# Kernel optimization log

Hardware: AMD Instinct MI355X
Metric: run time of the kernel (lower is better)

The kernel has to match this reference:

```python
import math
import jax, jax.numpy as jnp
from jax import lax
import numpy as np

D_MODEL = 1024
BATCH = 4
SEQ = 8192
DEPTH = 1

HEAD_DIM = 64
N_HEADS = D_MODEL // HEAD_DIM
H_A = N_HEADS // 2
H_B = N_HEADS - H_A
G_B = 2
R_B = H_B // G_B
BLK_A = 256
TOPK_A = 3
QC_A = 32
CMP_LEN = 32
CMP_STRIDE = 16
CMP_HIDDEN = 256
SEL_BLK = 64
SEL_TOPK = 16
WINDOW = 512
QC_B = 64
N_BUCKETS = 32
MAX_DIST = 128
FFN_HIDDEN = ((8 * D_MODEL // 3 + 255) // 256) * 256
ADA_CHUNKS = 6
PAD_MULT = 256
W_IN_COLS = 3 * H_A * HEAD_DIM + H_B * HEAD_DIM + 6 * G_B * HEAD_DIM + 3 * H_B
NEG = -1e30
BIG = 1e9
EPS = 1e-6


def rmsnorm(x, g):
    xf = x.astype(jnp.float32)
    y = xf * lax.rsqrt(jnp.mean(xf * xf, axis=-1, keepdims=True) + EPS)
    return (y * g.astype(jnp.float32)).astype(x.dtype)


def t5_bucket(dist):
    max_exact = N_BUCKETS // 2
    d = jnp.maximum(dist, 0)
    df = jnp.maximum(d, 1).astype(jnp.float32)
    large = max_exact + (jnp.log(df / max_exact) / math.log(MAX_DIST / max_exact)
                         * (N_BUCKETS - max_exact)).astype(jnp.int32)
    large = jnp.minimum(large, N_BUCKETS - 1)
    return jnp.where(d < max_exact, d, large)


def masked_softmax(logits, mask):
    z = jnp.where(mask, logits.astype(jnp.float32), NEG)
    p = jax.nn.softmax(z, axis=-1)
    return jnp.where(mask, p, 0.0)


def moba_attention(q, k, v, tab):
    B, H, Sp, D = q.shape
    nb = Sp // BLK_A
    n_sel = max(1, min(TOPK_A, nb - 1))
    scale = D ** -0.5
    kb = k.reshape(B, H, nb, BLK_A, D)
    vb = v.reshape(B, H, nb, BLK_A, D)
    kmean = jnp.mean(kb.astype(jnp.float32), axis=3)
    bi = jnp.arange(B)[:, None, None, None]
    hi = jnp.arange(H)[None, :, None, None]
    blk_ids = jnp.arange(nb)
    offs = jnp.arange(BLK_A)
    n_chunks = Sp // QC_A
    q_chunks = q.reshape(B, H, n_chunks, QC_A, D).transpose(2, 0, 1, 3, 4)

    def chunk(args):
        ci, qc = args
        pos_q = ci * QC_A + jnp.arange(QC_A)
        own = (ci * QC_A) // BLK_A
        s = jnp.einsum('bhqd,bhnd->bhqn', qc.astype(jnp.float32), kmean)
        s = jnp.where(blk_ids < own, s, -jnp.inf)
        top_s, top_i = lax.top_k(s, n_sel)
        sel_ok = jnp.isfinite(top_s)
        kg = kb[bi, hi, top_i]
        vg = vb[bi, hi, top_i]
        key_pos = top_i[..., None] * BLK_A + offs
        l_sel = jnp.einsum('bhqd,bhqnkd->bhqnk', qc, kg).astype(jnp.float32) * scale
        l_sel = l_sel + tab[hi[..., None], t5_bucket(pos_q[:, None, None] - key_pos)]
        l_sel = l_sel.reshape(B, H, QC_A, n_sel * BLK_A)
        m_sel = jnp.broadcast_to(sel_ok[..., None], (B, H, QC_A, n_sel, BLK_A)).reshape(B, H, QC_A, n_sel * BLK_A)
        k_own = lax.dynamic_slice_in_dim(k, own * BLK_A, BLK_A, axis=2)
        v_own = lax.dynamic_slice_in_dim(v, own * BLK_A, BLK_A, axis=2)
        own_pos = own * BLK_A + offs
        l_own = jnp.einsum('bhqd,bhkd->bhqk', qc, k_own).astype(jnp.float32) * scale
        l_own = l_own + tab[:, t5_bucket(pos_q[:, None] - own_pos[None, :])]
        m_own = jnp.broadcast_to(own_pos[None, :] <= pos_q[:, None], l_own.shape)
        p = masked_softmax(jnp.concatenate([l_sel, l_own], axis=-1),
                           jnp.concatenate([m_sel, m_own], axis=-1)).astype(v.dtype)
        p_sel, p_own = p[..., :n_sel * BLK_A], p[..., n_sel * BLK_A:]
        return (jnp.einsum('bhqk,bhqkd->bhqd', p_sel, vg.reshape(B, H, QC_A, n_sel * BLK_A, D))
                + jnp.einsum('bhqk,bhkd->bhqd', p_own, v_own))

    out = lax.map(chunk, (jnp.arange(n_chunks), q_chunks))
    return out.transpose(1, 0, 3, 2, 4).reshape(B, Sp, H * D)


def compress(kv, pe, w1, w2):
    B, G, Sp, D = kv.shape
    n_cmp = (Sp - CMP_LEN) // CMP_STRIDE + 1
    idx = jnp.arange(n_cmp)[:, None] * CMP_STRIDE + jnp.arange(CMP_LEN)[None, :]
    blocks = kv[:, :, idx] + pe
    hid = jax.nn.gelu(blocks.reshape(B, G, n_cmp, CMP_LEN * D) @ w1)
    return hid @ w2


def nsa_attention(q, k_cmp, v_cmp, k_sel, v_sel, k_win, v_win, gates, tab):
    B, G, R, Sp, D = q.shape
    scale = D ** -0.5
    n_cmp = k_cmp.shape[2]
    nb = Sp // SEL_BLK
    n_sel = min(SEL_TOPK, nb)
    cmp_end = jnp.arange(n_cmp) * CMP_STRIDE + CMP_LEN - 1
    cs = jnp.arange(n_cmp)[:, None] * CMP_STRIDE
    ss = jnp.arange(nb)[None, :] * SEL_BLK
    overlap = ((cs < ss + SEL_BLK) & (cs + CMP_LEN > ss)).astype(jnp.float32)
    ksb = k_sel.reshape(B, G, nb, SEL_BLK, D)
    vsb = v_sel.reshape(B, G, nb, SEL_BLK, D)
    k_win_p = jnp.pad(k_win, ((0, 0), (0, 0), (WINDOW, 0), (0, 0)))
    v_win_p = jnp.pad(v_win, ((0, 0), (0, 0), (WINDOW, 0), (0, 0)))
    bi = jnp.arange(B)[:, None, None, None]
    gi = jnp.arange(G)[None, :, None, None]
    hb = jnp.arange(H_B).reshape(1, G, R, 1, 1)
    blk_ids = jnp.arange(nb)
    offs = jnp.arange(SEL_BLK)
    win_offs = jnp.arange(WINDOW + QC_B)
    n_chunks = Sp // QC_B
    q_chunks = q.reshape(B, G, R, n_chunks, QC_B, D).transpose(3, 0, 1, 2, 4, 5)
    g_chunks = gates.reshape(B, G, R, n_chunks, QC_B, 3).transpose(3, 0, 1, 2, 4, 5)

    def chunk(args):
        ci, qc, gc = args
        pos_q = ci * QC_B + jnp.arange(QC_B)
        l_c = jnp.einsum('bgrqd,bgnd->bgrqn', qc, k_cmp).astype(jnp.float32) * scale
        p_c = masked_softmax(l_c, cmp_end[None, :] <= pos_q[:, None])
        o_c = jnp.einsum('bgrqn,bgnd->bgrqd', p_c.astype(v_cmp.dtype), v_cmp)
        imp = jnp.einsum('bgrqn,nj->bgqj', p_c, overlap)
        cur = pos_q // SEL_BLK
        ok = blk_ids[None, :] <= cur[:, None]
        forced = (blk_ids[None, :] == 0) | (blk_ids[None, :] == cur[:, None]) | (blk_ids[None, :] == cur[:, None] - 1)
        score = jnp.where(ok, jnp.where(forced, BIG, imp), -jnp.inf)
        top_s, top_i = lax.top_k(score, n_sel)
        sel_ok = jnp.isfinite(top_s)
        kg = ksb[bi, gi, top_i]
        vg = vsb[bi, gi, top_i]
        n_keys = n_sel * SEL_BLK
        key_pos = (top_i[..., None] * SEL_BLK + offs).reshape(B, G, QC_B, n_keys)
        l_s = jnp.einsum('bgrqd,bgqnkd->bgrqnk', qc, kg).reshape(B, G, R, QC_B, n_keys).astype(jnp.float32) * scale
        l_s = l_s + tab[hb, t5_bucket(pos_q[:, None] - key_pos)[:, :, None]]
        m_s = ((key_pos <= pos_q[:, None]) & jnp.repeat(sel_ok, SEL_BLK, axis=-1))[:, :, None]
        p_s = masked_softmax(l_s, m_s).astype(v_sel.dtype)
        o_s = jnp.einsum('bgrqk,bgqkd->bgrqd', p_s, vg.reshape(B, G, QC_B, n_keys, D))
        kw = lax.dynamic_slice_in_dim(k_win_p, ci * QC_B, WINDOW + QC_B, axis=2)
        vw = lax.dynamic_slice_in_dim(v_win_p, ci * QC_B, WINDOW + QC_B, axis=2)
        w_pos = ci * QC_B - WINDOW + win_offs
        dist = pos_q[:, None] - w_pos[None, :]
        m_w = (dist >= 0) & (dist < WINDOW) & (w_pos[None, :] >= 0)
        l_w = jnp.einsum('bgrqd,bgkd->bgrqk', qc, kw).astype(jnp.float32) * scale
        l_w = l_w + tab[:, t5_bucket(dist)].reshape(G, R, QC_B, WINDOW + QC_B)
        p_w = masked_softmax(l_w, m_w).astype(v_win.dtype)
        o_w = jnp.einsum('bgrqk,bgkd->bgrqd', p_w, vw)
        return gc[..., 0:1] * o_c + gc[..., 1:2] * o_s + gc[..., 2:3] * o_w

    out = lax.map(chunk, (jnp.arange(n_chunks), q_chunks, g_chunks))
    return out.transpose(1, 0, 4, 2, 3, 5).reshape(B, Sp, G * R * D)


def setup_inputs(seed: int = 0) -> dict:
    key = jax.random.key(seed)
    ks = jax.random.split(key, 24)
    L, D, DH = DEPTH, D_MODEL, HEAD_DIM

    def nrm(k, shape, s):
        return jax.random.normal(k, shape, jnp.float32) * s

    def gain(k, shape):
        return 1.0 + 0.05 * jax.random.normal(k, shape, jnp.float32)

    return {
        'x': nrm(ks[0], (BATCH, SEQ, D), 1.0),
        'c': nrm(ks[1], (BATCH, D), 1.0),
        'rel_bias': nrm(ks[2], (N_BUCKETS, N_HEADS), 0.5),
        'w_ada': nrm(ks[3], (L, D, ADA_CHUNKS * D), 0.5 * D ** -0.5),
        'b_ada': nrm(ks[4], (L, ADA_CHUNKS * D), 0.01),
        'g_mix': gain(ks[5], (L, D)),
        'w_in': nrm(ks[6], (L, D, W_IN_COLS), D ** -0.5),
        'q_norm_a': gain(ks[7], (L, DH)),
        'k_norm_a': gain(ks[8], (L, DH)),
        'q_norm_b': gain(ks[9], (L, DH)),
        'k_norm_cmp': gain(ks[10], (L, DH)),
        'k_norm_sel': gain(ks[11], (L, DH)),
        'k_norm_win': gain(ks[12], (L, DH)),
        'cmp_pe_k': nrm(ks[13], (L, CMP_LEN, DH), 0.5),
        'cmp_w1_k': nrm(ks[14], (L, CMP_LEN * DH, CMP_HIDDEN), (CMP_LEN * DH) ** -0.5),
        'cmp_w2_k': nrm(ks[15], (L, CMP_HIDDEN, DH), CMP_HIDDEN ** -0.5),
        'cmp_pe_v': nrm(ks[16], (L, CMP_LEN, DH), 0.5),
        'cmp_w1_v': nrm(ks[17], (L, CMP_LEN * DH, CMP_HIDDEN), (CMP_LEN * DH) ** -0.5),
        'cmp_w2_v': nrm(ks[18], (L, CMP_HIDDEN, DH), CMP_HIDDEN ** -0.5),
        'w_out': nrm(ks[19], (L, D, D), D ** -0.5),
        'g_ffn': gain(ks[20], (L, D)),
        'w_gu': nrm(ks[21], (L, D, 2 * FFN_HIDDEN), D ** -0.5),
        'w_down': nrm(ks[22], (L, FFN_HIDDEN, D), FFN_HIDDEN ** -0.5),
    }


def reference(x, c, rel_bias, w_ada, b_ada, g_mix, w_in, q_norm_a, k_norm_a, q_norm_b,
              k_norm_cmp, k_norm_sel, k_norm_win, cmp_pe_k, cmp_w1_k, cmp_w2_k,
              cmp_pe_v, cmp_w1_v, cmp_w2_v, w_out, g_ffn, w_gu, w_down):
    B, S, D = x.shape
    DH = HEAD_DIM
    Sp = -(-S // PAD_MULT) * PAD_MULT
    tab = rel_bias.T
    tab_a, tab_b = tab[:H_A], tab[H_A:]
    sizes = [H_A * DH] * 3 + [H_B * DH] + [G_B * DH] * 6 + [3 * H_B]
    split_at = [int(v) for v in np.cumsum(sizes)[:-1]]

    def heads_a(t):
        return t.reshape(B, Sp, H_A, DH).transpose(0, 2, 1, 3)

    def kv_heads(t):
        return t.reshape(B, Sp, G_B, DH).transpose(0, 2, 1, 3)

    for l in range(DEPTH):
        mod = jax.nn.silu(c) @ w_ada[l] + b_ada[l]
        sh_m, sc_m, gt_m, sh_f, sc_f, gt_f = jnp.split(mod, ADA_CHUNKS, axis=-1)
        h = rmsnorm(x, g_mix[l]) * (1.0 + sc_m[:, None]) + sh_m[:, None]
        h = jnp.pad(h, ((0, 0), (0, Sp - S), (0, 0)))
        proj = h @ w_in[l]
        qa, ka, va, qb, kc, vc, ksl, vsl, kwn, vwn, gl = jnp.split(proj, split_at, axis=-1)
        qa = rmsnorm(heads_a(qa), q_norm_a[l])
        ka = rmsnorm(heads_a(ka), k_norm_a[l])
        o_a = moba_attention(qa, ka, heads_a(va), tab_a)
        qb = rmsnorm(qb.reshape(B, Sp, G_B, R_B, DH).transpose(0, 2, 3, 1, 4), q_norm_b[l])
        k_cmp = rmsnorm(compress(kv_heads(kc), cmp_pe_k[l], cmp_w1_k[l], cmp_w2_k[l]), k_norm_cmp[l])
        v_cmp = compress(kv_heads(vc), cmp_pe_v[l], cmp_w1_v[l], cmp_w2_v[l])
# ... rest of the reference not shown
```

## Files before the change

kernel.hip:

```cpp
#include <hip/hip_runtime.h>
#include <hip/hip_cooperative_groups.h>
#include <cstdint>
#include <cstdio>
namespace cg = cooperative_groups;
#define HYBRID 0
namespace pg8 {
#define PG8_LAS __attribute__((address_space(3)))
typedef unsigned short bf16_t;
typedef short bf16x8 __attribute__((ext_vector_type(8)));
typedef float f32x4 __attribute__((ext_vector_type(4)));
typedef unsigned u32x4 __attribute__((ext_vector_type(4)));
constexpr int BM = 256, BK = 64, HALF = 128, HTB = HALF * BK * 2  , STAGE_BYTES = 8 * HTB, NXCD = 8, WGM = 8;

__host__ __device__ __forceinline__ int lds_byte(int r, int c) { const int st = (r >> 4) * 2 + (c >> 5), rr = r & 15, cc = c & 31, ob = rr * 64 + cc * 2; return st * 1024 + (ob ^ (((ob >> 9) & 1) << 5)); }
__host__ __device__ __forceinline__ void stage_rc(int b, int& R, int& C) { const int st = b / 1024, sb = b % 1024, swz = sb ^ (((sb >> 9) & 1) << 5); R = (st >> 1) * 16 + swz / 64; C = (st & 1) * 32 + (swz % 64) / 2; }
__host__ __device__ __forceinline__ int perm32(int rho) { const int n = rho >> 4, i = rho & 15; return 8 * (i >> 2) + 4 * n + (i & 3); }

struct Unit { int pm, pn; };
struct Gemm { const bf16_t* A; const bf16_t* Bt; int M, N, K; };

struct StaticOrder {
    int nM, nN, nwg, G, c;
    __host__ __device__ void init(int M, int N, int G_, int c_) { nM = M / BM; nN = N / BM; nwg = nM * nN; G = G_; c = c_; }
    __host__ __device__ bool next(int i, Unit& u) const {
// ... 283 lines not shown
#define GAS __attribute__((address_space(1)))
#define LAS __attribute__((address_space(3)))
typedef unsigned short bf16;
typedef unsigned v4u __attribute__((ext_vector_type(4)));
typedef float f32x4 __attribute__((ext_vector_type(4)));
#define LDS_WAIT() asm volatile("s_waitcnt lgkmcnt(0)" ::: "memory")
#define VM_WAIT() asm volatile("s_waitcnt vmcnt(0)" ::: "memory")
__device__ __forceinline__ unsigned f2bf(float f) { unsigned u = __builtin_bit_cast(unsigned, f); return (u + 0x7fffu + ((u >> 16) & 1u)) >> 16; }
__device__ __forceinline__ unsigned pk2(float lo, float hi) { return f2bf(lo) | (f2bf(hi) << 16); }
__device__ __forceinline__ float bf2f(bf16 v) { return __builtin_bit_cast(float, (unsigned)v << 16); }
__device__ __forceinline__ float wave_sum(float v) {
#pragma unroll
    for (int o = 1; o < 64; o <<= 1) v += __shfl_xor(v, o);
    return v;
}
struct Args { const float* in[23]; float* out; unsigned char* ws; int ph_lo, ph_hi, flags, pad; };
struct Frame { LAS unsigned char* lds; int tid, lane, wave, vcu, G; };

struct MapId { __device__ __forceinline__ size_t off(int n, int k, int K) const { return (size_t)n * K + k; } };
struct MapWin { __device__ __forceinline__ size_t off(int n, int k, int K) const { const int s = n >> 6, d = n & 63; return (size_t)(256 * (s >> 2) + 128 * (d >> 5) + 32 * (s & 3) + (d & 31)) * K + k; } };
struct MapWgu { __device__ __forceinline__ size_t off(int n, int k, int K) const { const int up = n >= FF, hdn = up ? n - FF : n; return (size_t)(256 * (hdn >> 7) + 128 * up + (hdn & 127)) * K + k; } };
struct MapFrag { __device__ __forceinline__ size_t off(int n, int k, int K) const { return ((size_t)((k >> 4) * 8 + (n >> 5)) * 64 + ((k >> 3) & 1) * 32 + (n & 31)) * 8 + (k & 7); } };
template <class Map>
__device__ __forceinline__ void transpose_item(const float* __restrict__ W, int K, int N, bf16* WT, LAS float* scr, int item, int lane, const Map& map) {
    const int nblk = (N + 63) / 64, kb = item / nblk, nb = item % nblk, k0 = 64 * kb, n0 = 64 * nb;
    const int nc = n0 + 4 * (lane & 15); const bool nin = nc < N;
    f32x4 v[16];
#pragma unroll
    for (int i = 0; i < 16; ++i) { const int kk = 4 * i + (lane >> 4); v[i] = nin ? *(const GAS f32x4*)(W + (size_t)(k0 + kk) * N + nc) : (f32x4){0.f, 0.f, 0.f, 0.f}; }
#pragma unroll
    for (int i = 0; i < 16; ++i) { const int kk = 4 * i + (lane >> 4); LAS float* d = scr + (4 * (lane & 15)) * 68 + kk; d[0] = v[i][0]; d[68] = v[i][1]; d[136] = v[i][2]; d[204] = v[i][3]; }
// ... 31 lines not shown
        for (int i = 0; i < 8; ++i) { const int idx = F.lane + 64 * i, bb = idx >> 7, kk = idx & 127; scr[kk * 4 + bb] = silu_acc(c[bb * DM + ks * 128 + kk]); }
        LDS_WAIT(); asm volatile("" ::: "memory");
#pragma unroll 8
        for (int k = 0; k < 128; ++k) { const float w = w_ada[(size_t)(ks * 128 + k) * 6144 + n]; const f32x4 sv = *(const LAS f32x4*)(scr + 4 * k);
            acc0 += sv[0] * w; acc1 += sv[1] * w; acc2 += sv[2] * w; acc3 += sv[3] * w; }
        LDS_WAIT(); asm volatile("" ::: "memory");
        float* o = modp + (size_t)ks * 4 * 6144 + n; o[0] = acc0; o[6144] = acc1; o[2 * 6144] = acc2; o[3 * 6144] = acc3; }
    float* cbp = (float*)(ws + WS_CBP);
    for (int t = NGW / 2 - 1 - gw; t >= 0 && t < 256; t += NGW) { const int kv = t & 1, cg_ = (t >> 1) & 3, ic = t >> 3; const int n = cg_ * 64 + F.lane;
        const float* pe = kv ? a.in[16] : a.in[13]; const float* w1 = kv ? a.in[17] : a.in[14]; float acc = 0.f;
#pragma unroll 8
        for (int i = ic * 64; i < ic * 64 + 64; ++i) acc += pe[i] * w1[(size_t)i * 256 + n];
        cbp[(ic * 2 + kv) * 256 + n] = acc; }
}
__device__ __forceinline__ void norm_rows(Frame& F, const float* in, const f32x4 (&gs)[4], const f32x4 (&sh)[4], bf16* out) {
#pragma unroll 4
    for (int i = 0; i < 16; ++i) { const int row = F.vcu * 128 + F.wave * 16 + i;
        const GAS f32x4* xr = (const GAS f32x4*)(in + (size_t)row * DM) + F.lane;
        f32x4 v[4]; float ss = 0.f;
#pragma unroll
        for (int j = 0; j < 4; ++j) { v[j] = xr[64 * j]; ss += (v[j].x * v[j].x + v[j].y * v[j].y) + (v[j].z * v[j].z + v[j].w * v[j].w); }
        const float rs = rsqrtf(wave_sum(ss) * (1.f / DM) + 1e-6f);
        GAS unsigned long long* o8 = (GAS unsigned long long*)(out + (size_t)row * DM) + F.lane;
#pragma unroll
        for (int j = 0; j < 4; ++j) { const f32x4 y = v[j] * rs * gs[j] + sh[j]; o8[64 * j] = (unsigned long long)pk2(y.x, y.y) | ((unsigned long long)pk2(y.z, y.w) << 32); } }
}
__device__ __forceinline__ void phase_prologue_b(Frame& F, const Args& a) {
    unsigned char* ws = a.ws; const float* modp = (const float*)(ws + WS_MODP); const float* b_ada = a.in[4];
    if (F.wave == 0 && F.vcu < 96) { const int n = F.vcu * 64 + F.lane; float* mod = (float*)(ws + WS_MOD);
        for (int b = 0; b < 4; ++b) { float s = 0.f;
#pragma unroll
            for (int ks = 0; ks < 8; ++ks) s += modp[((size_t)ks * 4 + b) * 6144 + n];
            mod[b * 6144 + n] = s + b_ada[n]; } }
    const int b = F.vcu >> 6; const float* g = a.in[5];
    f32x4 gs[4], sh[4];
#pragma unroll
    for (int j = 0; j < 4; ++j) { const int c0 = 4 * F.lane + 256 * j; f32x4 s0 = {0.f, 0.f, 0.f, 0.f}, s1 = {0.f, 0.f, 0.f, 0.f};
#pragma unroll
        for (int ks = 0; ks < 8; ++ks) { s0 += *(const f32x4*)(modp + ((size_t)ks * 4 + b) * 6144 + c0); s1 += *(const f32x4*)(modp + ((size_t)ks * 4 + b) * 6144 + DM + c0); }
        s0 += *(const f32x4*)(b_ada + c0); s1 += *(const f32x4*)(b_ada + DM + c0);
// ... 100 lines not shown
#define ATT_ABL 0
#endif
#ifndef ATT_STAGGER
#define ATT_STAGGER 0
#endif
#ifndef ATT_SLEEP
#define ATT_SLEEP 24
#endif
namespace ATT_NS {
using bf16x8 = __attribute__((ext_vector_type(8))) short;
using s16x4 = __attribute__((ext_vector_type(4))) short;
using f32x16 = __attribute__((ext_vector_type(16))) float;
using u32x4 = __attribute__((ext_vector_type(4))) unsigned;
typedef LAS const char* lds_cptr;
typedef short v4i16_t __attribute__((ext_vector_type(4)));
constexpr int SLOT = 16384, NSLOT = 4, LDS_OST = 65536, LDS_LUT = 98304, LDS_IMP = 100352, LDS_SELM = 133120, LDS_MISC = 134144, LDS_WSF = 134400, LDS_ATT_END = 136448;
constexpr float LOG2E = 1.4426950408889634f;
#define MFMA32(a, b, c) __builtin_amdgcn_mfma_f32_32x32x16_bf16(a, b, c, 0, 0, 0)
#define ATT_WAIT_BAR(N) asm volatile("s_waitcnt vmcnt(" #N ") lgkmcnt(0)\n\ts_barrier" ::: "memory")
__device__ __forceinline__ void glds16(const void* gsrc, unsigned lds_dst) { unsigned keep;
    asm volatile("s_mov_b32 %0, m0\n\ts_mov_b32 m0, %2\n\ts_nop 0\n\tglobal_load_lds_dwordx4 %1, off\n\ts_mov_b32 m0, %0" : "=&s"(keep) : "v"(gsrc), "s"(lds_dst) : "memory"); }
typedef float f32x2_t __attribute__((ext_vector_type(2))); typedef __bf16 bf16x2_t __attribute__((ext_vector_type(2)));
__device__ __forceinline__ unsigned cvtpk(float lo, float hi) { f32x2_t v = {lo, hi}; bf16x2_t b = __builtin_convertvector(v, bf16x2_t); return __builtin_bit_cast(unsigned, b); }
__device__ __forceinline__ s16x4 vtr(lds_cptr p) { return __builtin_bit_cast(s16x4, __builtin_amdgcn_ds_read_tr16_b64_v4i16((LAS v4i16_t*)p)); }
__device__ __forceinline__ int t5_bucket(int d) {
    if (d < 16) return d;
    int b = 16;
    b += (d >= 19); b += (d >= 21); b += (d >= 24); b += (d >= 27); b += (d >= 31); b += (d >= 35); b += (d >= 40); b += (d >= 46);
    b += (d >= 52); b += (d >= 59); b += (d >= 67); b += (d >= 77); b += (d >= 87); b += (d >= 99); b += (d >= 113);
    return b;
}
// ... 196 lines not shown
    for (int task = vcu * 8 + wid; task < 8192; task += G * 8) { const int w = task & 7, i = (task >> 3) & 31, bh = task >> 8; const int qpos = 256 * i + 32 * w + r32;
        const bf16* QA = P.qkv + ((size_t)bh * SEQ) * 64;
        bf16x8 qr[4];
#pragma unroll
        for (int d0 = 0; d0 < 4; ++d0) qr[d0] = *(const bf16x8*)(QA + (size_t)qpos * 64 + d0 * 16 + hi * 8);
        const unsigned m = moba_gate32(P, bh >> 3, bh & 7, i, qr, r32, hi);
        if (hi == 0) P.selg[(size_t)bh * SEQ + qpos] = m; }
}
__device__ __forceinline__ void moba_lut(const Ctx& c, const AttnPtrs& P, int h) {
    LAS float* lut = (LAS float*)(c.lds + LDS_LUT);
    if (threadIdx.x < 115) lut[threadIdx.x] = (threadIdx.x == 0) ? -INFINITY : (P.rel_bias[t5_bucket(threadIdx.x - 1) * 16 + h] - P.rel_bias[31 * 16 + h]) * LOG2E;
}
__device__ __forceinline__ void moba_past_item(const Ctx& c, const AttnPtrs& P, int b, int h, int j) {
    const int bh = b * 8 + h, tid = threadIdx.x;
    const bf16* QA = P.qkv + ((size_t)bh * SEQ) * 64; const bf16* KA = QA + QKV_BIG + (size_t)256 * j * 64; const bf16* VA = QA + 2 * QKV_BIG + (size_t)256 * j * 64;
    moba_lut(c, P, h);
    const LAS float* lut = (const LAS float*)(c.lds + LDS_LUT);
    { const int lane = fresh_lane(); const unsigned lds0 = (unsigned)(uintptr_t)c.lds;
      const bf16* ks = KA + ((8 * c.wid + (lane >> 3)) * 64 + (((lane & 7) ^ (((8 * c.wid + (lane >> 3)) >> 1) & 7)) << 3)); const bf16* vs = VA + ((16 * (c.wid & 3) + (lane >> 2)) * 64 + (c.wid >> 2) * 32 + (lane & 3) * 8);
#pragma unroll
      for (int tt = 0; tt < 4; ++tt) { glds16(ks + tt * 4096, (unsigned)__builtin_amdgcn_readfirstlane(lds0 + c.wid * 1024 + tt * SLOT)); glds16(vs + tt * 4096, (unsigned)__builtin_amdgcn_readfirstlane(lds0 + 8192 + c.wid * 1024 + tt * SLOT)); } }
    LAS unsigned short* list = (LAS unsigned short*)(c.lds + LDS_IMP);
    LAS unsigned* wcnt = (LAS unsigned*)(c.lds + LDS_MISC) + 8;
    const unsigned* sg = P.selg + (size_t)bh * SEQ;
    if (tid < 256) list[tid] = (unsigned short)((256 * j + tid) | (3 << 13));
    int total = 256;
    for (int base = (j + 1) * 256; base < SEQ; base += 512) {
        const int q = base + tid; const unsigned m = (q < SEQ) ? sg[q] : 0u; const bool sel = (m >> j) & 1u;
        const unsigned long long bal = __ballot(sel);
        if ((tid & 63) == 0) wcnt[c.wid] = (unsigned)__popcll(bal);
        asm volatile("s_waitcnt vmcnt(0) lgkmcnt(0)\n\ts_barrier" ::: "memory");
        int off = total, tot = 0;
#pragma unroll
        for (int w = 0; w < 8; ++w) { const int v = (int)wcnt[w]; off += (w < c.wid) ? v : 0; tot += v; }
        if (sel) list[off + __popcll(bal & ((1ull << (tid & 63)) - 1ull))] = (unsigned short)(q | (__popc(m & ((1u << j) - 1u)) << 13));
        total += tot;
        asm volatile("s_waitcnt lgkmcnt(0)\n\ts_barrier" ::: "memory");
    }
    total = __builtin_amdgcn_readfirstlane(total);
    { const int npad = (32 - (total & 31)) & 31; if (tid < npad) list[total + tid] = 0xFFFFu; }
    const int nchunks = (total + 31) >> 5;
    asm volatile("s_waitcnt vmcnt(0) lgkmcnt(0)\n\ts_barrier" ::: "memory");
    for (int ch = c.wid; ch < nchunks; ch += 8) {
        const int lane = fresh_lane(), r32 = lane & 31, hi = lane >> 5;
        const lds_cptr kp0 = (lds_cptr)c.lds + r32 * 128;
        const lds_cptr vp0 = (lds_cptr)c.lds + 8192 + ((lane >> 4) & 1) * 32 + (lane & 3) * 8 + (4 * hi + ((lane & 15) >> 2)) * 64;
        const unsigned e = list[32 * ch + r32]; const bool valid = e != 0xFFFFu; const int q = valid ? (int)(e & 0x1FFFu) : SEQ - 1;
        bf16x8 qr[4];
#pragma unroll
        for (int d0 = 0; d0 < 4; ++d0) qr[d0] = *(const bf16x8*)(QA + (size_t)q * 64 + d0 * 16 + hi * 8);
// ... 35 lines not shown
            a1 += (f32x4){__uint_as_float(pv.z << 16), __uint_as_float(pv.z & 0xffff0000u), __uint_as_float(pv.w << 16), __uint_as_float(pv.w & 0xffff0000u)}; }
        const float inv = 1.f / Lt; a0 *= inv; a1 *= inv;
        const u32x4 w = {cvtpk(a0[0], a0[1]), cvtpk(a0[2], a0[3]), cvtpk(a1[0], a1[1]), cvtpk(a1[2], a1[3])};
        *(u32x4*)(P.mix + (size_t)tok * DM + h * 64 + chn * 8) = w; }
}

__device__ __forceinline__ void nsa_item(const Ctx& c, const AttnPtrs& P, int b, int g, int ci, int flags = 0) {
    const int ql = 8 * c.wid + (c.r32 >> 2), rh = c.r32 & 3, qpos = 64 * ci + ql, hb = 4 * g + rh;
    const int qw0 = 64 * ci + 8 * c.wid;
    const bf16* QB = P.qkv + 3 * QKV_BIG + ((size_t)(b * 8 + hb) * SEQ) * 64;
    const bf16* KS = P.qkv + 4 * QKV_BIG + 2 * QKV_SMALL + ((size_t)(b * 2 + g) * SEQ) * 64; const bf16* VS = KS + QKV_SMALL; const bf16* KW = KS + 2 * QKV_SMALL; const bf16* VW = KS + 3 * QKV_SMALL;
    const bf16* KC = P.kcmp + (size_t)(b * 2 + g) * 512 * 64; const bf16* VC = P.vcmp + (size_t)(b * 2 + g) * 512 * 64;
    bf16x8 qr[4];
#pragma unroll
    for (int d0 = 0; d0 < 4; ++d0) qr[d0] = *(const bf16x8*)(QB + (size_t)qpos * 64 + d0 * 16 + c.hi * 8);
    const float* gp = P.gates + ((size_t)b * SEQ + qpos) * 24 + hb * 3; float g0 = gp[0], g1 = gp[1], g2 = gp[2];
    asm volatile("" : "+v"(qr[0]), "+v"(qr[1]), "+v"(qr[2]), "+v"(qr[3]), "+v"(g0), "+v"(g1), "+v"(g2));
    LAS float* lutall = (LAS float*)(c.lds + LDS_LUT);
    if (threadIdx.x < 460) { const int hh = threadIdx.x / 115, d = threadIdx.x % 115; lutall[hh * 128 + d] = (d == 0) ? -INFINITY : (P.rel_bias[t5_bucket(d - 1) * 16 + 8 + 4 * g + hh] - P.rel_bias[31 * 16 + 8 + 4 * g + hh]) * LOG2E; }
    const LAS float* lut = lutall + rh * 128;
    LAS float* imp = (LAS float*)(c.lds + LDS_IMP);
    LAS unsigned* selm = (LAS unsigned*)(c.lds + LDS_SELM);
    f32x16 o[2]; float l_reg; float fr[16];
    LAS float* park = (LAS float*)(c.lds + LDS_OST) + c.wid * 1024 + c.lane;
    LAS float* park1 = (LAS float*)(c.lds + LDS_IMP) + c.wid * 1024 + c.lane;
    const int nct = (4 * ci + 3 + 63) >> 6;
    const int nlim = (qpos >= 31) ? ((qpos - 31) >> 4) : -1;
    l_reg = 0.f;
    if (!(flags & 16)) run_stream<false>(c, KC, VC, 0, nct,
        [&](int t, lds_cptr kp, f32x16& s0, f32x16& s1) { qk_tile(s0, s1, kp, qr); },
        [&](int t, lds_cptr vp, f32x16& s0, f32x16& s1) { hook_cmp(s0, s1, nlim - 64 * t - 4 * c.hi, 0.f); l_reg += rowsum32(s0, s1); });
    const float Lc = pair_sum(l_reg); const float cbn = Lc > 0.f ? -__builtin_amdgcn_logf(Lc) : -INFINITY;
    o[0] = f32x16{}; o[1] = f32x16{};
    {
        float carry = 0.f;
        if (!(flags & 32)) run_stream<true>(c, KC, VC, 0, nct,
          [&](int t, lds_cptr kp, f32x16& s0, f32x16& s1) { qk_tile(s0, s1, kp, qr); },
          [&](int t, lds_cptr vp, f32x16& s0, f32x16& s1) {
            hook_cmp(s0, s1, nlim - 64 * t - 4 * c.hi, cbn);
#pragma unroll
            for (int half = 0; half < 2; ++half) {
                float g4[4], e[4];
#pragma unroll
                for (int a = 0; a < 4; ++a) { const float x0 = half ? s1[4 * a] : s0[4 * a], x1 = half ? s1[4 * a + 1] : s0[4 * a + 1], x2 = half ? s1[4 * a + 2] : s0[4 * a + 2], x3 = half ? s1[4 * a + 3] : s0[4 * a + 3];
                    float gs = (x0 + x1) + (x2 + x3), es = x3;
                    gs += __shfl_xor(gs, 1); gs += __shfl_xor(gs, 2); es += __shfl_xor(es, 1); es += __shfl_xor(es, 2);
                    g4[a] = gs; e[a] = es; }
                float x[4];
#pragma unroll
                for (int a = 0; a < 4; ++a) { auto rr = __builtin_amdgcn_permlane32_swap(__float_as_uint(e[a]), __float_as_uint(e[a]), false, false); x[a] = __uint_as_float(c.hi ? rr[0] : rr[1]); }
                const int jb = 16 * t + 8 * half;
                float iv[4];
                if (c.hi) {
#pragma unroll
                    for (int a = 0; a < 4; ++a) iv[a] = g4[a] + x[a]; }
                else { iv[0] = g4[0] + carry; iv[1] = g4[1] + x[0]; iv[2] = g4[2] + x[1]; iv[3] = g4[3] + x[2]; carry = x[3]; }
                if (rh == 0) {
#pragma unroll
                    for (int a = 0; a < 4; ++a) imp[ql * 128 + jb + 2 * a + c.hi] = iv[a]; }
            }
            pv_tile<false>(o, vp, s0, s1, 0u);
        });
    }
    {
        asm volatile("s_waitcnt lgkmcnt(0)\n\ts_barrier" ::: "memory");
        const int qq = 8 * c.wid + (c.lane >> 3), cc = c.lane & 7;
        unsigned m0 = 0u, m1 = 0u, m2w = 0u, m3 = 0u;
        if (ci <= 15) { m0 = (ci == 31) ? 0xffffffffu : ((2u << ci) - 1u); }
        else {
            float v[16];
#pragma unroll
            for (int k = 0; k < 16; ++k) { const int j = cc + 8 * k; v[k] = (j >= 1 && j <= ci - 2) ? imp[qq * 128 + j] : -INFINITY; }
            for (int it = 0; it < 13; ++it) {
                float m = v[0]; int jb = cc;
#pragma unroll
                for (int k = 1; k < 16; ++k) if (v[k] > m) { m = v[k]; jb = cc + 8 * k; }
#pragma unroll
                for (int sft = 1; sft < 8; sft <<= 1) { const float mo = __shfl_xor(m, sft); const int jo = __shfl_xor(jb, sft); if (mo > m || (mo == m && jo < jb)) { m = mo; jb = jo; } }
                if (m > -INFINITY) { const unsigned bit = 1u << (jb & 31); const int wsel = jb >> 5;
                    m0 |= (wsel == 0) ? bit : 0u; m1 |= (wsel == 1) ? bit : 0u; m2w |= (wsel == 2) ? bit : 0u; m3 |= (wsel == 3) ? bit : 0u;
#pragma unroll
                    for (int k = 0; k < 16; ++k) if (cc + 8 * k == jb) v[k] = -INFINITY; }
            }
            m0 |= 1u;
#pragma unroll
            for (int z = 0; z < 2; ++z) { const int jf = ci - z; const unsigned bit = 1u << (jf & 31); const int wsel = jf >> 5;
                m0 |= (wsel == 0) ? bit : 0u; m1 |= (wsel == 1) ? bit : 0u; m2w |= (wsel == 2) ? bit : 0u; m3 |= (wsel == 3) ? bit : 0u; }
        }
        if (cc == 0) { selm[qq * 4 + 0] = m0; selm[qq * 4 + 1] = m1; selm[qq * 4 + 2] = m2w; selm[qq * 4 + 3] = m3; }
        asm volatile("s_waitcnt lgkmcnt(0)\n\ts_barrier" ::: "memory");
    }
    row_factors(c, g0, fr);
#pragma unroll
    for (int r = 0; r < 16; ++r) { park[r * 64] = o[0][r] * fr[r]; park1[r * 64] = o[1][r] * fr[r]; }
    {
        const unsigned w0 = selm[ql * 4 + 0], w1 = selm[ql * 4 + 1], w2 = selm[ql * 4 + 2], w3 = selm[ql * 4 + 3];
        o[0] = f32x16{}; o[1] = f32x16{}; l_reg = 0.f;
        auto sel_pred = [&](int t) -> bool { const unsigned wsel = (t < 32) ? w0 : (t < 64) ? w1 : (t < 96) ? w2 : w3; return (wsel >> (t & 31)) & 1u; };
        auto sel_one = [&](int t, lds_cptr kp, lds_cptr vp) { const bool pred = sel_pred(t); if (!__any(pred)) return; const int key0 = 64 * t;
            f32x16 s0, s1; qk_tile(s0, s1, kp, qr);
            if (qw0 - key0 - 63 >= 113) { hook_exp(s0, s1); const float rs = rowsum32(s0, s1); l_reg += pred ? rs : 0.f;
                if (__all(pred)) pv_tile<false>(o, vp, s0, s1, 0u); else pv_tile<true>(o, vp, s0, s1, pred ? 0xffffffffu : 0u); }
            else { hook_near(s0, s1, qpos - key0 - 4 * c.hi, lut); const float rs = rowsum32(s0, s1); l_reg += pred ? rs : 0.f;
                if (__all(pred)) pv_tile<false>(o, vp, s0, s1, 0u); else pv_tile<true>(o, vp, s0, s1, pred ? 0xffffffffu : 0u); } };
        if (!(flags & 4)) run_stream_pairs(c, KS, VS, 0, ci + 1, sel_one,
            [&](int t, lds_cptr kpA, lds_cptr vpA, lds_cptr kpB, lds_cptr vpB) {
                if (qw0 - 64 * (t + 1) - 63 >= 113) {
// ... 27 lines not shown
                pv_tile<false>(o, vp, s0, s1, 0u); });
        const float Lw = pair_sum(l_reg);
        row_factors(c, g2 / Lw, fr);
#pragma unroll
        for (int r = 0; r < 16; ++r) { o[0][r] = park[r * 64] + o[0][r] * fr[r]; o[1][r] = park1[r * 64] + o[1][r] * fr[r]; }
        asm volatile("s_waitcnt lgkmcnt(0)" ::: "memory");
    }
    bf16* dst = P.mix + ((size_t)b * SEQ + 64 * ci + 8 * c.wid) * DM + 512 + g * 256;
    store_rows(c, o, dst, [](int row) { return (size_t)(row >> 2) * DM + (row & 3) * 64; });
    asm volatile("s_waitcnt lgkmcnt(0)\n\ts_barrier" ::: "memory");
}

__device__ __forceinline__ void attn_phase(LAS unsigned char* lds, const AttnPtrs& P, unsigned* qcounter, int flags) {
    Ctx c = make_ctx(lds, threadIdx.x);
    LAS unsigned* misc = (LAS unsigned*)(c.lds + LDS_MISC);
    for (;;) {
        if (threadIdx.x == 0) misc[0] = __hip_atomic_fetch_add(qcounter, 1u, __ATOMIC_RELAXED, __HIP_MEMORY_SCOPE_AGENT);
        asm volatile("s_waitcnt vmcnt(0) lgkmcnt(0)\n\ts_barrier" ::: "memory");
        const unsigned k = misc[0];
        asm volatile("s_waitcnt lgkmcnt(0)\n\ts_barrier" ::: "memory");
        if (k >= 2048u) break;
        const bool is_mp = k >= 512u && k < 1536u;
        if (flags & (is_mp ? 2 : 1)) continue;
        if (k < 512u) { const int s_ = 127 - (int)(k >> 3), bg = k & 7; nsa_item(c, P, bg >> 1, bg & 1, s_, flags); }
        else if (k < 1536u) { const int kk = (int)k - 512, j = kk >> 5, bh = kk & 31; moba_past_item(c, P, bh >> 3, bh & 7, j); }
        else { const int kk = (int)k - 1536; const int s_ = 63 - (kk >> 3), bg = kk & 7; nsa_item(c, P, bg >> 1, bg & 1, s_, flags); }
    }
}
#undef MFMA32
#undef ATT_WAIT_BAR
// ... 65 lines not shown
#define SEAM(k) do { if (IN(k) && IN((k) + 1)) { if ((k) == 0) grid.sync(); else xcd_barrier(xbar); } } while (0)
    if (IN(0)) { phase_prologue_a(F, a); } SEAM(0);
    if (IN(1)) { phase_prologue_b(F, a); } SEAM(1);
    if (IN(2)) {
        pg8::Gemm g{(const pg8::bf16_t*)(ws + WS_H), (const pg8::bf16_t*)(ws + WS_WIN), TOK, NIN_PAD, DM}; pg8::StaticOrder S; S.init(TOK, NIN_PAD, F.G, (int)blockIdx.x);
        pg8::EpiInProj E{(pg8::bf16_t*)(ws + WS_QKV), (float*)(ws + WS_GATES), (float*)(ws + WS_KMP), a.in[7], a.in[8], a.in[9], a.in[11], a.in[12]};
        pg8::gemm_phase<pg8::EpiInProj, pg8::StaticOrder, true, true>(F.lds, g, S, E);
    } SEAM(2);
    if (IN(3)) {
        att::moba_gate_phase(P, F.vcu, F.G, F.tid);
        for (int unit = F.vcu; unit < 256; unit += F.G)
            cmpr::compress_unit(F.lds, unit, (const bf16*)(ws + WS_QKV), (const bf16*)(ws + WS_W1K), (const bf16*)(ws + WS_W1V), (const bf16*)(ws + WS_W2K), (const bf16*)(ws + WS_W2V),
                                (const float*)(ws + WS_CBP), a.in[10], (bf16*)(ws + WS_KCMP), (bf16*)(ws + WS_VCMP));
    } SEAM(3);
    if (IN(4)) {
                att::attn_phase(F.lds, P, (unsigned*)(ws + WS_CTL) + 64, a.flags);
    } SEAM(4);
    if (IN(5)) { att::moba_merge_pass(P, F.vcu, F.G, F.tid); } SEAM(5);
    if (IN(6)) {
        pg8::Gemm g{(const pg8::bf16_t*)(ws + WS_MIX), (const pg8::bf16_t*)(ws + WS_WOUT), TOK, DM, DM}; pg8::StaticOrder S; S.init(TOK, DM, F.G, (int)blockIdx.x);
        pg8::EpiOutProj E{a.in[0], a.out, (const float*)(ws + WS_MOD) + 2 * DM};
        pg8::gemm_phase<pg8::EpiOutProj, pg8::StaticOrder, true, true>(F.lds, g, S, E);
    } SEAM(6);
    if (IN(7)) { phase_norm2(F, a); } SEAM(7);
    if (IN(8)) {
        pg8::Gemm g{(const pg8::bf16_t*)(ws + WS_H), (const pg8::bf16_t*)(ws + WS_WGU), TOK, 2 * FF, DM}; pg8::StaticOrder S; S.init(TOK, 2 * FF, F.G, (int)blockIdx.x);
        pg8::EpiGateUp E{(pg8::bf16_t*)(ws + WS_ACT)};
        pg8::gemm_phase<pg8::EpiGateUp, pg8::StaticOrder, true, true>(F.lds, g, S, E);
    } SEAM(8);
    if (IN(9)) {
        pg8::Gemm g{(const pg8::bf16_t*)(ws + WS_ACT), (const pg8::bf16_t*)(ws + WS_WDN), TOK, DM, FF}; pg8::StaticOrder S; S.init(TOK, DM, F.G, (int)blockIdx.x);
        pg8::EpiDown E{a.out, (const float*)(ws + WS_MOD) + 5 * DM};
        pg8::gemm_phase<pg8::EpiDown, pg8::StaticOrder, true, true>(F.lds, g, S, E);
    }
#undef IN
#undef SEAM
}

static void launch_phases(const Args& base, int lo, int hi, int grid, hipStream_t stream, int flags = 0) {
    Args a = base; a.ph_lo = lo; a.ph_hi = hi; a.flags = flags;
    if (hi - lo > 1) { void* args[] = {&a}; (void)hipLaunchCooperativeKernel((const void*)mk_fwd, dim3(grid), dim3(NTHREADS), args, LDS_BYTES, stream); }
    else hipLaunchKernelGGL(mk_fwd, dim3(grid), dim3(NTHREADS), LDS_BYTES, stream, a);
}
extern "C" void kernel_launch(void* const* d_in, const int* in_sizes, int n_in, void* d_out, int out_size, void* d_ws, size_t ws_size, hipStream_t stream) {
    static int grid = 0;
    if (grid == 0) {
        int dev = 0, cus = 0, per_cu = 0;
        if (n_in != 23 || ws_size < 480 * MiB || hipGetDevice(&dev) != hipSuccess || hipDeviceGetAttribute(&cus, hipDeviceAttributeMultiprocessorCount, dev) != hipSuccess) { grid = -1; return; }
        if (hipFuncSetAttribute((const void*)mk_fwd, hipFuncAttributeMaxDynamicSharedMemorySize, LDS_BYTES) != hipSuccess) { grid = -1; return; }
        if (hipOccupancyMaxActiveBlocksPerMultiprocessor(&per_cu, (const void*)mk_fwd, NTHREADS, LDS_BYTES) != hipSuccess || per_cu < 1) { grid = -1; return; }
        grid = cus;
    }
    if (grid < 0) return;
    (void)hipMemsetAsync((char*)d_ws + WS_CTL, 0, CTL_ZERO_BYTES, stream);
    Args a{};
// ... 34 lines not shown
```

Measured before the change: 1.668 ms.

## Fuse NSA compressed two-pass softmax into one pass and hoist bias LUTs

The NSA compressed branch drops its separate first pass that computed the softmax normaliser. It accumulates unnormalised probabilities and the row sum in a single stream and applies 1/L afterwards, both to the block-importance scores (now stored as per-head bf16 tables) and to the output through the gate factor. The T5 bias LUT for all 16 heads is built once per workgroup at the start of the attention phase instead of per item. Two smaller changes vectorise the MoBA selection-list build with uint4 loads and four ballots, and batch four rows per iteration in the RMSNorm routine. Debug flags are removed. Storing importance in bf16 and deferring normalisation can change top-k block selection when scores are close, and the extra LUT region uses more LDS.

```diff
diff --git a/kernel.hip b/kernel.hip
--- a/kernel.hip
+++ b/kernel.hip
@@ -321,7 +321,7 @@
     for (int o = 1; o < 64; o <<= 1) v += __shfl_xor(v, o);
     return v;
 }
-struct Args { const float* in[23]; float* out; unsigned char* ws; int ph_lo, ph_hi, flags, pad; };
+struct Args { const float* in[23]; float* out; unsigned char* ws; int ph_lo, ph_hi; };
 struct Frame { LAS unsigned char* lds; int tid, lane, wave, vcu, G; };
 
 struct MapId { __device__ __forceinline__ size_t off(int n, int k, int K) const { return (size_t)n * K + k; } };
@@ -383,16 +383,27 @@
         cbp[(ic * 2 + kv) * 256 + n] = acc; }
 }
 __device__ __forceinline__ void norm_rows(Frame& F, const float* in, const f32x4 (&gs)[4], const f32x4 (&sh)[4], bf16* out) {
-#pragma unroll 4
-    for (int i = 0; i < 16; ++i) { const int row = F.vcu * 128 + F.wave * 16 + i;
-        const GAS f32x4* xr = (const GAS f32x4*)(in + (size_t)row * DM) + F.lane;
-        f32x4 v[4]; float ss = 0.f;
-#pragma unroll
-        for (int j = 0; j < 4; ++j) { v[j] = xr[64 * j]; ss += (v[j].x * v[j].x + v[j].y * v[j].y) + (v[j].z * v[j].z + v[j].w * v[j].w); }
-        const float rs = rsqrtf(wave_sum(ss) * (1.f / DM) + 1e-6f);
-        GAS unsigned long long* o8 = (GAS unsigned long long*)(out + (size_t)row * DM) + F.lane;
-#pragma unroll
-        for (int j = 0; j < 4; ++j) { const f32x4 y = v[j] * rs * gs[j] + sh[j]; o8[64 * j] = (unsigned long long)pk2(y.x, y.y) | ((unsigned long long)pk2(y.z, y.w) << 32); } }
+    for (int i0 = 0; i0 < 16; i0 += 4) {
+        f32x4 v[4][4]; float ss[4];
+#pragma unroll
+        for (int r = 0; r < 4; ++r) { const int row = F.vcu * 128 + F.wave * 16 + i0 + r; const GAS f32x4* xr = (const GAS f32x4*)(in + (size_t)row * DM) + F.lane;
+#pragma unroll
+            for (int j = 0; j < 4; ++j) v[r][j] = xr[64 * j]; }
+#pragma unroll
+        for (int r = 0; r < 4; ++r) { float s = 0.f;
+#pragma unroll
+            for (int j = 0; j < 4; ++j) s += (v[r][j].x * v[r][j].x + v[r][j].y * v[r][j].y) + (v[r][j].z * v[r][j].z + v[r][j].w * v[r][j].w);
+            ss[r] = s; }
+#pragma unroll
+        for (int o_ = 1; o_ < 64; o_ <<= 1) {
+#pragma unroll
+            for (int r = 0; r < 4; ++r) ss[r] += __shfl_xor(ss[r], o_); }
+#pragma unroll
+        for (int r = 0; r < 4; ++r) { const int row = F.vcu * 128 + F.wave * 16 + i0 + r; const float rs = rsqrtf(ss[r] * (1.f / DM) + 1e-6f);
+            GAS unsigned long long* o8 = (GAS unsigned long long*)(out + (size_t)row * DM) + F.lane;
+#pragma unroll
+            for (int j = 0; j < 4; ++j) { const f32x4 y = v[r][j] * rs * gs[j] + sh[j]; o8[64 * j] = (unsigned long long)pk2(y.x, y.y) | ((unsigned long long)pk2(y.z, y.w) << 32); } }
+    }
 }
 __device__ __forceinline__ void phase_prologue_b(Frame& F, const Args& a) {
     unsigned char* ws = a.ws; const float* modp = (const float*)(ws + WS_MODP); const float* b_ada = a.in[4];
@@ -523,7 +534,7 @@
 using u32x4 = __attribute__((ext_vector_type(4))) unsigned;
 typedef LAS const char* lds_cptr;
 typedef short v4i16_t __attribute__((ext_vector_type(4)));
-constexpr int SLOT = 16384, NSLOT = 4, LDS_OST = 65536, LDS_LUT = 98304, LDS_IMP = 100352, LDS_SELM = 133120, LDS_MISC = 134144, LDS_WSF = 134400, LDS_ATT_END = 136448;
+constexpr int SLOT = 16384, NSLOT = 4, LDS_OST = 65536, LDS_LUT = 98304, LDS_IMP = 100352, LDS_SELM = 133120, LDS_MISC = 134144, LDS_WSF = 134400, LDS_LUTG = 136448  , LDS_ATT_END = 144640;
 constexpr float LOG2E = 1.4426950408889634f;
 #define MFMA32(a, b, c) __builtin_amdgcn_mfma_f32_32x32x16_bf16(a, b, c, 0, 0, 0)
 #define ATT_WAIT_BAR(N) asm volatile("s_waitcnt vmcnt(" #N ") lgkmcnt(0)\n\ts_barrier" ::: "memory")
@@ -750,8 +761,7 @@
 __device__ __forceinline__ void moba_past_item(const Ctx& c, const AttnPtrs& P, int b, int h, int j) {
     const int bh = b * 8 + h, tid = threadIdx.x;
     const bf16* QA = P.qkv + ((size_t)bh * SEQ) * 64; const bf16* KA = QA + QKV_BIG + (size_t)256 * j * 64; const bf16* VA = QA + 2 * QKV_BIG + (size_t)256 * j * 64;
-    moba_lut(c, P, h);
-    const LAS float* lut = (const LAS float*)(c.lds + LDS_LUT);
+    const LAS float* lut = (const LAS float*)(c.lds + LDS_LUTG) + h * 128;
     { const int lane = fresh_lane(); const unsigned lds0 = (unsigned)(uintptr_t)c.lds;
       const bf16* ks = KA + ((8 * c.wid + (lane >> 3)) * 64 + (((lane & 7) ^ (((8 * c.wid + (lane >> 3)) >> 1) & 7)) << 3)); const bf16* vs = VA + ((16 * (c.wid & 3) + (lane >> 2)) * 64 + (c.wid >> 2) * 32 + (lane & 3) * 8);
 #pragma unroll
@@ -761,15 +771,20 @@
     const unsigned* sg = P.selg + (size_t)bh * SEQ;
     if (tid < 256) list[tid] = (unsigned short)((256 * j + tid) | (3 << 13));
     int total = 256;
-    for (int base = (j + 1) * 256; base < SEQ; base += 512) {
-        const int q = base + tid; const unsigned m = (q < SEQ) ? sg[q] : 0u; const bool sel = (m >> j) & 1u;
-        const unsigned long long bal = __ballot(sel);
-        if ((tid & 63) == 0) wcnt[c.wid] = (unsigned)__popcll(bal);
+    for (int base = (j + 1) * 256; base < SEQ; base += 2048) {
+        const int q0 = base + 4 * tid; uint4 m4 = make_uint4(0u, 0u, 0u, 0u); if (q0 < SEQ) m4 = *(const uint4*)(sg + q0);
+        const unsigned long long b0 = __ballot((m4.x >> j) & 1u), b1 = __ballot((m4.y >> j) & 1u), b2 = __ballot((m4.z >> j) & 1u), b3 = __ballot((m4.w >> j) & 1u);
+        const int c0 = (int)__popcll(b0), c1 = (int)__popcll(b1), c2 = (int)__popcll(b2), c3 = (int)__popcll(b3);
+        if ((tid & 63) == 0) wcnt[c.wid] = (unsigned)(c0 + c1 + c2 + c3);
         asm volatile("s_waitcnt vmcnt(0) lgkmcnt(0)\n\ts_barrier" ::: "memory");
         int off = total, tot = 0;
 #pragma unroll
         for (int w = 0; w < 8; ++w) { const int v = (int)wcnt[w]; off += (w < c.wid) ? v : 0; tot += v; }
-        if (sel) list[off + __popcll(bal & ((1ull << (tid & 63)) - 1ull))] = (unsigned short)(q | (__popc(m & ((1u << j) - 1u)) << 13));
+        const unsigned long long below = (1ull << (tid & 63)) - 1ull; const unsigned lowj = (1u << j) - 1u;
+        if ((m4.x >> j) & 1u) list[off + __popcll(b0 & below)] = (unsigned short)((q0 + 0) | (__popc(m4.x & lowj) << 13)); off += c0;
+        if ((m4.y >> j) & 1u) list[off + __popcll(b1 & below)] = (unsigned short)((q0 + 1) | (__popc(m4.y & lowj) << 13)); off += c1;
+        if ((m4.z >> j) & 1u) list[off + __popcll(b2 & below)] = (unsigned short)((q0 + 2) | (__popc(m4.z & lowj) << 13)); off += c2;
+        if ((m4.w >> j) & 1u) list[off + __popcll(b3 & below)] = (unsigned short)((q0 + 3) | (__popc(m4.w & lowj) << 13));
         total += tot;
         asm volatile("s_waitcnt lgkmcnt(0)\n\ts_barrier" ::: "memory");
     }
@@ -835,11 +850,8 @@
     bf16x8 qr[4];
 #pragma unroll
     for (int d0 = 0; d0 < 4; ++d0) qr[d0] = *(const bf16x8*)(QB + (size_t)qpos * 64 + d0 * 16 + c.hi * 8);
-    const float* gp = P.gates + ((size_t)b * SEQ + qpos) * 24 + hb * 3; float g0 = gp[0], g1 = gp[1], g2 = gp[2];
-    asm volatile("" : "+v"(qr[0]), "+v"(qr[1]), "+v"(qr[2]), "+v"(qr[3]), "+v"(g0), "+v"(g1), "+v"(g2));
-    LAS float* lutall = (LAS float*)(c.lds + LDS_LUT);
-    if (threadIdx.x < 460) { const int hh = threadIdx.x / 115, d = threadIdx.x % 115; lutall[hh * 128 + d] = (d == 0) ? -INFINITY : (P.rel_bias[t5_bucket(d - 1) * 16 + 8 + 4 * g + hh] - P.rel_bias[31 * 16 + 8 + 4 * g + hh]) * LOG2E; }
-    const LAS float* lut = lutall + rh * 128;
+    asm volatile("" : "+v"(qr[0]), "+v"(qr[1]), "+v"(qr[2]), "+v"(qr[3]));
+    const LAS float* lut = (const LAS float*)(c.lds + LDS_LUTG) + (8 + hb) * 128;
     LAS float* imp = (LAS float*)(c.lds + LDS_IMP);
     LAS unsigned* selm = (LAS unsigned*)(c.lds + LDS_SELM);
     f32x16 o[2]; float l_reg; float fr[16];
@@ -847,26 +859,21 @@
     LAS float* park1 = (LAS float*)(c.lds + LDS_IMP) + c.wid * 1024 + c.lane;
     const int nct = (4 * ci + 3 + 63) >> 6;
     const int nlim = (qpos >= 31) ? ((qpos - 31) >> 4) : -1;
-    l_reg = 0.f;
-    if (!(flags & 16)) run_stream<false>(c, KC, VC, 0, nct,
-        [&](int t, lds_cptr kp, f32x16& s0, f32x16& s1) { qk_tile(s0, s1, kp, qr); },
-        [&](int t, lds_cptr vp, f32x16& s0, f32x16& s1) { hook_cmp(s0, s1, nlim - 64 * t - 4 * c.hi, 0.f); l_reg += rowsum32(s0, s1); });
-    const float Lc = pair_sum(l_reg); const float cbn = Lc > 0.f ? -__builtin_amdgcn_logf(Lc) : -INFINITY;
-    o[0] = f32x16{}; o[1] = f32x16{};
+    LAS bf16* impt = (LAS bf16*)(c.lds + ((rh & 2) ? LDS_IMP : LDS_OST)) + ((rh & 1) * 64 + ql) * 128;
+    l_reg = 0.f; o[0] = f32x16{}; o[1] = f32x16{};
     {
         float carry = 0.f;
-        if (!(flags & 32)) run_stream<true>(c, KC, VC, 0, nct,
+        run_stream<true>(c, KC, VC, 0, nct,
           [&](int t, lds_cptr kp, f32x16& s0, f32x16& s1) { qk_tile(s0, s1, kp, qr); },
           [&](int t, lds_cptr vp, f32x16& s0, f32x16& s1) {
-            hook_cmp(s0, s1, nlim - 64 * t - 4 * c.hi, cbn);
+            hook_cmp(s0, s1, nlim - 64 * t - 4 * c.hi, 0.f);
+            l_reg += rowsum32(s0, s1);
 #pragma unroll
             for (int half = 0; half < 2; ++half) {
                 float g4[4], e[4];
 #pragma unroll
                 for (int a = 0; a < 4; ++a) { const float x0 = half ? s1[4 * a] : s0[4 * a], x1 = half ? s1[4 * a + 1] : s0[4 * a + 1], x2 = half ? s1[4 * a + 2] : s0[4 * a + 2], x3 = half ? s1[4 * a + 3] : s0[4 * a + 3];
-                    float gs = (x0 + x1) + (x2 + x3), es = x3;
-                    gs += __shfl_xor(gs, 1); gs += __shfl_xor(gs, 2); es += __shfl_xor(es, 1); es += __shfl_xor(es, 2);
-                    g4[a] = gs; e[a] = es; }
+                    g4[a] = (x0 + x1) + (x2 + x3); e[a] = x3; }
                 float x[4];
 #pragma unroll
                 for (int a = 0; a < 4; ++a) { auto rr = __builtin_amdgcn_permlane32_swap(__float_as_uint(e[a]), __float_as_uint(e[a]), false, false); x[a] = __uint_as_float(c.hi ? rr[0] : rr[1]); }
@@ -876,13 +883,14 @@
 #pragma unroll
                     for (int a = 0; a < 4; ++a) iv[a] = g4[a] + x[a]; }
                 else { iv[0] = g4[0] + carry; iv[1] = g4[1] + x[0]; iv[2] = g4[2] + x[1]; iv[3] = g4[3] + x[2]; carry = x[3]; }
-                if (rh == 0) {
-#pragma unroll
-                    for (int a = 0; a < 4; ++a) imp[ql * 128 + jb + 2 * a + c.hi] = iv[a]; }
+#pragma unroll
+                for (int a = 0; a < 4; ++a) impt[jb + 2 * a + c.hi] = (bf16)f2bf(iv[a]);
             }
             pv_tile<false>(o, vp, s0, s1, 0u);
         });
     }
+    const float Lc = pair_sum(l_reg); const float invLc = Lc > 0.f ? 1.f / Lc : 0.f;
+    { LAS float* wsfw = (LAS float*)(c.lds + LDS_WSF) + c.wid * 64; if (c.hi == 0) wsfw[32 + c.r32] = invLc; }
     {
         asm volatile("s_waitcnt lgkmcnt(0)\n\ts_barrier" ::: "memory");
         const int qq = 8 * c.wid + (c.lane >> 3), cc = c.lane & 7;
@@ -890,8 +898,12 @@
         if (ci <= 15) { m0 = (ci == 31) ? 0xffffffffu : ((2u << ci) - 1u); }
         else {
             float v[16];
-#pragma unroll
-            for (int k = 0; k < 16; ++k) { const int j = cc + 8 * k; v[k] = (j >= 1 && j <= ci - 2) ? imp[qq * 128 + j] : -INFINITY; }
+            const LAS float* il = (const LAS float*)(c.lds + LDS_WSF) + c.wid * 64 + 32 + 4 * (c.lane >> 3);
+            const float i0 = il[0], i1 = il[1], i2 = il[2], i3 = il[3];
+            const LAS bf16* ta = (const LAS bf16*)(c.lds + LDS_OST) + qq * 128; const LAS bf16* tb = (const LAS bf16*)(c.lds + LDS_IMP) + qq * 128;
+#pragma unroll
+            for (int k = 0; k < 16; ++k) { const int j = cc + 8 * k;
+                v[k] = (j >= 1 && j <= ci - 2) ? (bf2f(ta[j]) * i0 + bf2f(ta[64 * 128 + j]) * i1) + (bf2f(tb[j]) * i2 + bf2f(tb[64 * 128 + j]) * i3) : -INFINITY; }
             for (int it = 0; it < 13; ++it) {
                 float m = v[0]; int jb = cc;
 #pragma unroll
@@ -911,7 +923,9 @@
         if (cc == 0) { selm[qq * 4 + 0] = m0; selm[qq * 4 + 1] = m1; selm[qq * 4 + 2] = m2w; selm[qq * 4 + 3] = m3; }
         asm volatile("s_waitcnt lgkmcnt(0)\n\ts_barrier" ::: "memory");
     }
-    row_factors(c, g0, fr);
+    const float* gp = P.gates + ((size_t)b * SEQ + qpos) * 24 + hb * 3; float g0 = gp[0], g1 = gp[1], g2 = gp[2];
+    asm volatile("" : "+v"(g0), "+v"(g1), "+v"(g2));
+    row_factors(c, g0 * invLc, fr);
 #pragma unroll
     for (int r = 0; r < 16; ++r) { park[r * 64] = o[0][r] * fr[r]; park1[r * 64] = o[1][r] * fr[r]; }
     {
@@ -969,6 +983,10 @@
 __device__ __forceinline__ void attn_phase(LAS unsigned char* lds, const AttnPtrs& P, unsigned* qcounter, int flags) {
     Ctx c = make_ctx(lds, threadIdx.x);
     LAS unsigned* misc = (LAS unsigned*)(c.lds + LDS_MISC);
+    { LAS float* lutg = (LAS float*)(c.lds + LDS_LUTG);
+      for (int idx = threadIdx.x; idx < 16 * 115; idx += NTHREADS) { const int hh = idx / 115, d = idx % 115;
+          lutg[hh * 128 + d] = (d == 0) ? -INFINITY : (P.rel_bias[t5_bucket(d - 1) * 16 + hh] - P.rel_bias[31 * 16 + hh]) * LOG2E; }
+      asm volatile("s_waitcnt vmcnt(0) lgkmcnt(0)\n\ts_barrier" ::: "memory"); }
     for (;;) {
         if (threadIdx.x == 0) misc[0] = __hip_atomic_fetch_add(qcounter, 1u, __ATOMIC_RELAXED, __HIP_MEMORY_SCOPE_AGENT);
         asm volatile("s_waitcnt vmcnt(0) lgkmcnt(0)\n\ts_barrier" ::: "memory");
@@ -1064,7 +1082,7 @@
                                 (const float*)(ws + WS_CBP), a.in[10], (bf16*)(ws + WS_KCMP), (bf16*)(ws + WS_VCMP));
     } SEAM(3);
     if (IN(4)) {
-                att::attn_phase(F.lds, P, (unsigned*)(ws + WS_CTL) + 64, a.flags);
+                att::attn_phase(F.lds, P, (unsigned*)(ws + WS_CTL) + 64, 0);
     } SEAM(4);
     if (IN(5)) { att::moba_merge_pass(P, F.vcu, F.G, F.tid); } SEAM(5);
     if (IN(6)) {
@@ -1088,7 +1106,7 @@
 }
 
 static void launch_phases(const Args& base, int lo, int hi, int grid, hipStream_t stream, int flags = 0) {
-    Args a = base; a.ph_lo = lo; a.ph_hi = hi; a.flags = flags;
+    Args a = base; a.ph_lo = lo; a.ph_hi = hi; (void)flags;
     if (hi - lo > 1) { void* args[] = {&a}; (void)hipLaunchCooperativeKernel((const void*)mk_fwd, dim3(grid), dim3(NTHREADS), args, LDS_BYTES, stream); }
     else hipLaunchKernelGGL(mk_fwd, dim3(grid), dim3(NTHREADS), LDS_BYTES, stream, a);
 }
```

New measurement: 1.651 ms. No clear change (-1.0%).
